# Optimization experiments

Hardware: AMD Instinct MI355X
Metric: run time of the kernel (lower is better)

The kernel has to match this reference:

```python
"""Hybrid decoder layer with parallel head groups (Hymba-style integration).

One layer: RMSNorm -> a single combined input projection whose columns are split between
(A) a gated DeltaNet head group (short causal conv on q/k/v, per-head decay, chunked delta rule)
and (B) a forgetting-attention (FoX) head group (softmax attention plus a cumulative log-forget-gate
bias, swept in 128-query blocks). Both groups read the same normalised input. Their outputs are
concatenated over heads into a single output projection and added to the residual. This is followed
by RMSNorm -> SwiGLU FFN -> residual add, then a sigmoid-gated per-layer input embedding added to the
residual, and a final RMSNorm.

Inputs:  x (BATCH, SEQ, D_MODEL) float32, p (DEPTH, BATCH, SEQ, 256) float32, plus weights.
Output:  (BATCH, SEQ, D_MODEL)
"""
import jax, jax.numpy as jnp
from jax import lax
import numpy as np

D_MODEL = 1024
BATCH = 8
SEQ = 2048
DEPTH = 1

PLE_DIM = 256
MIX_WIDTH = D_MODEL
GDN_WIDTH = D_MODEL // 2
GDN_HEAD_DIM = 128
GDN_HEADS = GDN_WIDTH // GDN_HEAD_DIM
FOX_WIDTH = MIX_WIDTH - GDN_WIDTH
FOX_HEAD_DIM = 64
FOX_HEADS = FOX_WIDTH // FOX_HEAD_DIM
CONV_WIDTH = 4
CHUNK = 64
Q_BLOCK = 128
D_FF = -(-8 * D_MODEL // (3 * 256)) * 256
EPS = 1e-6

IN_SIZES = [3 * GDN_WIDTH, GDN_WIDTH, GDN_HEADS, GDN_HEADS, 3 * FOX_WIDTH, FOX_HEADS]
D_IN = sum(IN_SIZES)
IN_SPLITS = [sum(IN_SIZES[:i + 1]) for i in range(len(IN_SIZES) - 1)]


def rmsnorm(x, w):
    xf = x.astype(jnp.float32)
    y = xf * lax.rsqrt(jnp.mean(xf * xf, axis=-1, keepdims=True) + EPS)
    return (y * w.astype(jnp.float32)).astype(x.dtype)


def l2norm(x):
    return x * lax.rsqrt(jnp.sum(x * x, axis=-1, keepdims=True) + EPS)


def causal_depthwise_conv(x, w):
    c = x.shape[-1]
    return lax.conv_general_dilated(
        x, w.astype(x.dtype)[:, None, :], window_strides=(1,),
        padding=[(CONV_WIDTH - 1, 0)], dimension_numbers=('NWC', 'WIO', 'NWC'),
        feature_group_count=c)


def gated_delta_rule(q, k, v, g, beta):
    '''Chunked gated delta rule. q,k (B,S,H,dk), v (B,S,H,dv), g log-decay (B,S,H), beta (B,S,H).
    S_t = exp(g_t) (I - beta_t k_t k_t^T) S_{t-1} + beta_t k_t v_t^T ;  o_t = S_t^T q_t.'''
    b, s, h, dk = q.shape
    dv = v.shape[-1]
    n = s // CHUNK

    def chunk(t):
        return jnp.moveaxis(t.reshape((b, n, CHUNK, h) + t.shape[3:]), 3, 2)

    q = chunk(q * (dk ** -0.5))
    k, v, g, beta = chunk(k), chunk(v), chunk(g), chunk(beta)
    gc = jnp.cumsum(g, axis=-1)
    lower = jnp.tril(jnp.ones((CHUNK, CHUNK), bool))
    strict = jnp.tril(jnp.ones((CHUNK, CHUNK), bool), -1)
    diff = gc[..., :, None] - gc[..., None, :]
    decay = jnp.where(lower, jnp.exp(jnp.where(lower, diff, 0.0)), 0.0)
    kb = k * beta[..., None]
    vb = v * beta[..., None]
    kk = jnp.einsum('bnhid,bnhjd->bnhij', kb, k) * decay
    a_mat = jnp.where(strict, kk, 0.0) + jnp.eye(CHUNK, dtype=kk.dtype)
    rhs = jnp.concatenate([vb, kb * jnp.exp(gc)[..., None]], axis=-1)
    sol = lax.linalg.triangular_solve(a_mat, rhs, left_side=True, lower=True, unit_diagonal=True)
    u, w = sol[..., :dv], sol[..., dv:]
    qk = jnp.where(lower, jnp.einsum('bnhid,bnhjd->bnhij', q, k) * decay, 0.0)

    def step(state, xs):
        q_c, k_c, u_c, w_c, gc_c, qk_c = xs
        v_new = u_c - jnp.einsum('bhcd,bhde->bhce', w_c, state)
        o = (jnp.einsum('bhcd,bhde->bhce', q_c * jnp.exp(gc_c)[..., None], state)
             + jnp.einsum('bhij,bhje->bhie', qk_c, v_new))
        g_last = gc_c[..., -1]
        k_dec = k_c * jnp.exp(g_last[..., None] - gc_c)[..., None]
        state = state * jnp.exp(g_last)[..., None, None] + jnp.einsum('bhcd,bhce->bhde', k_dec, v_new)
        return state, o

    xs = tuple(jnp.moveaxis(t, 1, 0) for t in (q, k, u, w, gc, qk))
    state0 = jnp.zeros((b, h, dk, dv), jnp.float32)
    _, o = lax.scan(step, state0, xs)
    o = jnp.moveaxis(jnp.moveaxis(o, 0, 1), 2, 3)
    return o.reshape(b, s, h, dv)


def forgetting_attention(q, k, v, log_f):
    '''FoX: softmax(q.k/sqrt(d) + c_t - c_s) over s<=t, c = cumsum(log f). q,k,v (B,S,H,d), log_f (B,S,H).'''
    b, s, h, d = q.shape
    scale = d ** -0.5
    c = jnp.cumsum(log_f.astype(jnp.float32), axis=1).transpose(0, 2, 1)
    q, k, v = (t.transpose(0, 2, 1, 3) for t in (q, k, v))
    outs = []
    for blk in range(s // Q_BLOCK):
        q0, q1 = blk * Q_BLOCK, (blk + 1) * Q_BLOCK
        logits = jnp.einsum('bhqd,bhkd->bhqk', q[:, :, q0:q1], k[:, :, :q1],
                            preferred_element_type=jnp.float32) * scale
        logits = logits + c[:, :, q0:q1, None] - c[:, :, None, :q1]
        causal = jnp.arange(q0, q1)[:, None] >= jnp.arange(q1)[None, :]
        logits = jnp.where(causal, logits, -jnp.inf)
        prob = jax.nn.softmax(logits, axis=-1)
        outs.append(jnp.einsum('bhqk,bhkd->bhqd', prob.astype(v.dtype), v[:, :, :q1]))
    o = jnp.concatenate(outs, axis=2)
    return o.transpose(0, 2, 1, 3)


def setup_inputs(seed: int = 0) -> dict:
    key = jax.random.key(seed)
    ks = jax.random.split(key, 20)
    f32 = jnp.float32
    nrm = lambda k, shape, s: jax.random.normal(k, shape, f32) * s
    gain = lambda k, shape: 1.0 + 0.1 * jax.random.normal(k, shape, f32)
    dt = jnp.exp(jax.random.uniform(ks[5], (DEPTH, GDN_HEADS), f32) * (np.log(0.1) - np.log(0.001)) + np.log(0.001))
    dt_bias = dt + jnp.log(-jnp.expm1(-dt))
    return {
        'x': nrm(ks[0], (BATCH, SEQ, D_MODEL), 1.0),
        'p': nrm(ks[1], (DEPTH, BATCH, SEQ, PLE_DIM), 1.0),
        'attn_norm_w': gain(ks[2], (DEPTH, D_MODEL)),
        'w_in': nrm(ks[3], (DEPTH, D_MODEL, D_IN), D_MODEL ** -0.5),
        'conv_w': nrm(ks[4], (DEPTH, CONV_WIDTH, 3 * GDN_WIDTH), CONV_WIDTH ** -0.5),
        'a_log': jnp.log(jax.random.uniform(ks[6], (DEPTH, GDN_HEADS), f32, 1.0, 16.0)),
        'dt_bias': dt_bias,
        'gdn_norm_w': gain(ks[7], (DEPTH, GDN_HEAD_DIM)),
        'fox_f_bias': 3.0 + 0.5 * jax.random.normal(ks[8], (DEPTH, FOX_HEADS), f32),
        'w_out': nrm(ks[9], (DEPTH, MIX_WIDTH, D_MODEL), MIX_WIDTH ** -0.5),
        'ffn_norm_w': gain(ks[10], (DEPTH, D_MODEL)),
        'w_gate_up': nrm(ks[11], (DEPTH, D_MODEL, 2 * D_FF), D_MODEL ** -0.5),
        'w_down': nrm(ks[12], (DEPTH, D_FF, D_MODEL), D_FF ** -0.5),
        'ple_norm_w': gain(ks[13], (DEPTH, D_MODEL)),
        'w_ple_gate': nrm(ks[14], (DEPTH, D_MODEL, D_MODEL), D_MODEL ** -0.5),
        'w_ple_proj': nrm(ks[15], (DEPTH, PLE_DIM, D_MODEL), PLE_DIM ** -0.5),
        'final_norm_w': gain(ks[16], (D_MODEL,)),
    }


def reference(x, p, attn_norm_w, w_in, conv_w, a_log, dt_bias, gdn_norm_w, fox_f_bias, w_out,
              ffn_norm_w, w_gate_up, w_down, ple_norm_w, w_ple_gate, w_ple_proj, final_norm_w):
    b, s, _ = x.shape
    f32 = jnp.float32
    h = x
    for i in range(DEPTH):
        xn = rmsnorm(h, attn_norm_w[i])
        proj = xn @ w_in[i]
        g_qkv, g_z, g_a, g_b, f_qkv, f_f = jnp.split(proj, IN_SPLITS, axis=-1)

        g_qkv = jax.nn.silu(causal_depthwise_conv(g_qkv, conv_w[i])).astype(f32)
        gq, gk, gv = jnp.split(g_qkv.reshape(b, s, 3 * GDN_HEADS, GDN_HEAD_DIM), 3, axis=2)
        gq, gk = l2norm(gq), l2norm(gk)
        beta = jax.nn.sigmoid(g_b.astype(f32))
        g_decay = -jnp.exp(a_log[i].astype(f32)) * jax.nn.softplus(g_a.astype(f32) + dt_bias[i].astype(f32))
        o_g = gated_delta_rule(gq, gk, gv, g_decay, beta)
        o_g = o_g * lax.rsqrt(jnp.mean(o_g * o_g, axis=-1, keepdims=True) + EPS) * gdn_norm_w[i].astype(f32)
        o_g = o_g * jax.nn.silu(g_z.astype(f32)).reshape(b, s, GDN_HEADS, GDN_HEAD_DIM)
        o_g = o_g.reshape(b, s, GDN_WIDTH).astype(h.dtype)

        fq, fk, fv = jnp.split(f_qkv.reshape(b, s, 3 * FOX_HEADS, FOX_HEAD_DIM), 3, axis=2)
        log_f = jax.nn.log_sigmoid(f_f.astype(f32) + fox_f_bias[i].astype(f32))
        o_f = forgetting_attention(fq, fk, fv, log_f).reshape(b, s, FOX_WIDTH).astype(h.dtype)

        h = h + jnp.concatenate([o_g, o_f], axis=-1) @ w_out[i]

        hn = rmsnorm(h, ffn_norm_w[i])
        gate, up = jnp.split(hn @ w_gate_up[i], 2, axis=-1)
        h = h + (jax.nn.silu(gate) * up) @ w_down[i]

        ple_gate = jax.nn.sigmoid(rmsnorm(h, ple_norm_w[i]) @ w_ple_gate[i])
        h = h + ple_gate * (p[i] @ w_ple_proj[i])
    return rmsnorm(h, final_norm_w)
```

## Files before the change

### kernel.hip

```cpp
#include <hip/hip_runtime.h>
#include <hip/hip_cooperative_groups.h>
#include <cstdio>
#include <cstdint>
namespace cg = cooperative_groups;

typedef unsigned short u16;
typedef __attribute__((ext_vector_type(8))) short bf16x8;
typedef __attribute__((ext_vector_type(4))) float f32x4;

#define NTOK 16384
#define SEQ 2048
#define DM 1024
#define DFF 2816
#define PROJW 3072
#define NIN_PAD 3712
#define EPSV 1e-6f
#define NPHASE 10
#define SMEM_MAIN 71680

struct P {
  const float *x, *p, *attn_norm_w, *w_in, *conv_w, *a_log, *dt_bias, *gdn_norm_w, *fox_f_bias, *w_out,
      *ffn_norm_w, *w_gate_up, *w_down, *ple_norm_w, *w_ple_gate, *w_ple_proj, *final_norm_w;
  float* h;
  u16 *wt_in, *wt_out, *wt_gu, *wt_down, *wt_pg, *wt_pp;
  u16 *actA;
  u16 *pb;
  u16 *proj;
  u16 *vt;
  float *gates;
  float *cf;
  u16 *gM, *gC;
  u16 *gQ, *gO;
  u16 *gS;
  float *gdl;
  unsigned *counters;
  unsigned *bar;
  u16 *hb;
  float *rss;
};

typedef __attribute__((ext_vector_type(2))) float f32x2_t;
typedef __attribute__((ext_vector_type(2))) __bf16 bf16x2_t;
__device__ __forceinline__ u16 f2bf(float f) { return __builtin_bit_cast(u16, (__bf16)f); }
__device__ __forceinline__ float bf2f(u16 h) { return __uint_as_float(((unsigned)h) << 16); }
__device__ __forceinline__ unsigned pack2(float a, float b) {
  f32x2_t f = {a, b};
  return __builtin_bit_cast(unsigned, __builtin_convertvector(f, bf16x2_t));
}
__device__ __forceinline__ float siluf(float v) { return v / (1.f + __expf(-v)); }
__device__ __forceinline__ float sigmoidf_(float v) { return 1.f / (1.f + __expf(-v)); }
__device__ __forceinline__ f32x4 mfma16(bf16x8 a, bf16x8 b, f32x4 c) {
  return __builtin_amdgcn_mfma_f32_16x16x32_bf16(a, b, c, 0, 0, 0);
}
#define LDS_FENCE() asm volatile("s_waitcnt lgkmcnt(0)" ::: "memory")

__device__ __forceinline__ int colmap(int kind, int nn) {
  if (kind == 0) {
    if (nn < 2048) return nn;
    if (nn < 3584) return nn + 8;
    if (nn < 3588) return 2048 + (nn - 3584);
    if (nn < 3592) return 2052 + (nn - 3588);
    if (nn < 3600) return nn;
    return -1;
  } else if (kind == 2) {
    int i = nn >> 7, wc = (nn >> 6) & 1, u = (nn >> 5) & 1, j = nn & 31;
    return u * DFF + 64 * i + 32 * wc + j;
  }
  return nn;
}

__device__ void transpose_item(const float* __restrict__ src, int ldsrc, u16* __restrict__ dst, int K,
                               int kt, int nt, int kind, float* tile, const float* __restrict__ kscale = nullptr) {
  int tid = threadIdx.x;
  asm volatile("" : "+v"(tid));
  const int c = tid & 63, r0 = tid >> 6;
  const int ncol = colmap(kind, nt * 64 + c);
#pragma unroll 4
  for (int i = 0; i < 16; i++) {
    int r = r0 + 4 * i;
    float v = (ncol >= 0) ? src[(size_t)(kt * 64 + r) * ldsrc + ncol] : 0.f;
    if (kscale) v *= kscale[kt * 64 + r];
    tile[r * 65 + c] = v;
  }
  __syncthreads();
#pragma unroll 4
  for (int i = 0; i < 16; i++) {
    int rn = r0 + 4 * i;
    dst[(size_t)(nt * 64 + rn) * K + kt * 64 + c] = f2bf(tile[c * 65 + rn]);
  }
  __syncthreads();
}

__device__ __forceinline__ void rmsnorm_row(const float* src, const float* __restrict__ w,
                                            u16* dstb, float* dstf, int row) {
  const int lane = threadIdx.x & 63;
  float4 v[4];
  float ss = 0.f;
#pragma unroll
  for (int i = 0; i < 4; i++) {
    v[i] = *(const float4*)&src[(size_t)row * DM + i * 256 + lane * 4];
    ss += v[i].x * v[i].x + v[i].y * v[i].y + v[i].z * v[i].z + v[i].w * v[i].w;
  }
#pragma unroll
  for (int off = 32; off >= 1; off >>= 1) ss += __shfl_xor(ss, off);
  const float r = rsqrtf(ss * (1.f / DM) + EPSV);
#pragma unroll
  for (int i = 0; i < 4; i++) {
    const int col = i * 256 + lane * 4;
    float4 wv = *(const float4*)&w[col];
    float y0 = v[i].x * r * wv.x, y1 = v[i].y * r * wv.y, y2 = v[i].z * r * wv.z, y3 = v[i].w * r * wv.w;
    if (dstb) {
      uint2 o; o.x = pack2(y0, y1); o.y = pack2(y2, y3);
      *(uint2*)&dstb[(size_t)row * DM + col] = o;
    } else {
      *(float4*)&dstf[(size_t)row * DM + col] = make_float4(y0, y1, y2, y3);
    }
  }
}

__device__ void phase_prep(const P& p, unsigned char* smem) {
  float* tile = (float*)smem;
  if (blockIdx.x == 0 && threadIdx.x < 16) p.counters[threadIdx.x] = 0u;
  for (int i = blockIdx.x * 256 + threadIdx.x; i < 3 * NTOK; i += gridDim.x * 256) p.rss[i] = 0.f;
  for (int it = blockIdx.x; it < 16 * 58; it += gridDim.x) transpose_item(p.w_in, 3600, p.wt_in, 1024, it % 16, it / 16, 0, tile);
  const int wave = threadIdx.x >> 6, lane = threadIdx.x & 63;
  for (int rb = blockIdx.x; rb < NTOK / 4; rb += gridDim.x) {
    const int row = rb * 4 + wave;
    rmsnorm_row(p.x, p.attn_norm_w, p.actA, nullptr, row);
    float4 pv = *(const float4*)&p.p[(size_t)row * 256 + lane * 4];
    uint2 o; o.x = pack2(pv.x, pv.y); o.y = pack2(pv.z, pv.w);
    *(uint2*)&p.pb[(size_t)row * 256 + lane * 4] = o;
  }
}

__device__ void phase_rmsnorm(const float* src, const float* w, u16* dstb, float* dstf) {
  const int wave = threadIdx.x >> 6;
  for (int rb = blockIdx.x; rb < NTOK / 4; rb += gridDim.x) rmsnorm_row(src, w, dstb, dstf, rb * 4 + wave);
}

__device__ void phase_final(const P& p) {
  const int wave = threadIdx.x >> 6, lane = threadIdx.x & 63;
  for (int rb = blockIdx.x; rb < NTOK / 4; rb += gridDim.x) {
    const int row = rb * 4 + wave;
    const float r = rsqrtf(p.rss[2 * NTOK + row] * (1.f / DM) + EPSV);
#pragma unroll
    for (int i = 0; i < 4; i++) {
      const int col = i * 256 + lane * 4;
      float4 v = *(const float4*)&p.h[(size_t)row * DM + col];
      const float4 wv = *(const float4*)&p.final_norm_w[col];
      v.x *= r * wv.x; v.y *= r * wv.y; v.z *= r * wv.z; v.w *= r * wv.w;
      *(float4*)&p.h[(size_t)row * DM + col] = v;
    }
  }
}

#define GK 64
struct GemmSmem { u16 a[2][128 * GK]; u16 b[2][128 * GK]; };

template <bool SWAP>
__device__ __forceinline__ void gemm_tile(const u16* __restrict__ A, int lda, const u16* __restrict__ Bt, int ldb,
                                          int K, int m0, int n0, GemmSmem& s, f32x4 (&acc)[4][4]) {
  int tid = threadIdx.x;
  asm volatile("" : "+v"(tid));
  const int lane = tid & 63, wave = tid >> 6;
  const int wr = wave >> 1, wc = wave & 1;
  const int l15 = lane & 15, g = lane >> 4;
  const int nk = K / GK;
  const int drow = 8 * wave + (lane >> 3);
  const int dchunk = (lane & 7) ^ ((4 * (wave & 1) + (lane >> 4)) & 7);
  const u16* Ap = A + (size_t)(m0 + drow) * lda + dchunk * 8;
  const u16* Bp = Bt + (size_t)(n0 + drow) * ldb + dchunk * 8;
  const size_t sa = (size_t)32 * lda, sb = (size_t)32 * ldb;
#define G_DMA(bufi, koff) do { \
    _Pragma("unroll") for (int _i = 0; _i < 4; _i++) { \
      __builtin_amdgcn_global_load_lds((const unsigned*)(Ap + _i * sa + (koff)), (unsigned*)&s.a[bufi][(32 * _i + 8 * wave) * GK], 16, 0, 0); \
      __builtin_amdgcn_global_load_lds((const unsigned*)(Bp + _i * sb + (koff)), (unsigned*)&s.b[bufi][(32 * _i + 8 * wave) * GK], 16, 0, 0); \
    } } while (0)
  const int fo0 = l15 * GK + ((g ^ (l15 >> 1)) * 8);
  const int fo1 = l15 * GK + (((4 + g) ^ (l15 >> 1)) * 8);
  G_DMA(0, 0);
  asm volatile("s_waitcnt vmcnt(0)" ::: "memory");
  __builtin_amdgcn_s_barrier();
  asm volatile("" ::: "memory");
  for (int kt = 0; kt < nk; kt++) {
    const int buf = kt & 1;
    if (kt + 1 < nk) { if (buf) G_DMA(0, (kt + 1) * GK); else G_DMA(1, (kt + 1) * GK); }
    const u16* sa_ = &s.a[buf][(wr * 64) * GK];
    const u16* sb_ = &s.b[buf][(wc * 64) * GK];
#pragma unroll
    for (int ks = 0; ks < 2; ks++) {
      const int fo = ks ? fo1 : fo0;
      bf16x8 af[4], bfr[4];
#pragma unroll
      for (int mi = 0; mi < 4; mi++) af[mi] = *(const bf16x8*)&sa_[mi * 16 * GK + fo];
#pragma unroll
      for (int ni = 0; ni < 4; ni++) bfr[ni] = *(const bf16x8*)&sb_[ni * 16 * GK + fo];
#pragma unroll
      for (int mi = 0; mi < 4; mi++)
#pragma unroll
        for (int ni = 0; ni < 4; ni++) acc[mi][ni] = SWAP ? mfma16(bfr[ni], af[mi], acc[mi][ni]) : mfma16(af[mi], bfr[ni], acc[mi][ni]);
    }
    asm volatile("s_waitcnt vmcnt(0) lgkmcnt(0)" ::: "memory");
    __builtin_amdgcn_s_barrier();
    asm volatile("" ::: "memory");
  }
}

#define ZERO_ACC(acc) _Pragma("unroll") for (int _i = 0; _i < 4; _i++) _Pragma("unroll") for (int _j = 0; _j < 4; _j++) acc[_i][_j] = (f32x4){0.f, 0.f, 0.f, 0.f};

__device__ __forceinline__ void row_sumsq_add(f32x4 (&sq)[4][4], float* rss, int row0, int l15, int g) {
#pragma unroll
  for (int mi = 0; mi < 4; mi++) {
    float v = 0.f;
#pragma unroll
    for (int ni = 0; ni < 4; ni++) v += (sq[mi][ni][0] + sq[mi][ni][1]) + (sq[mi][ni][2] + sq[mi][ni][3]);
    v += __shfl_xor(v, 16);
    v += __shfl_xor(v, 32);
    if (g == 0) atomicAdd(&rss[row0 + mi * 16 + l15], v);
  }
}

__device__ void phase_inproj(const P& p, unsigned char* smem) {
  GemmSmem& s = *(GemmSmem*)smem;
  const int lane = threadIdx.x & 63, wave = threadIdx.x >> 6, wr = wave >> 1, wc = wave & 1, l15 = lane & 15, g = lane >> 4;
  const int ntiles = 128 * 29;
  for (int tl = blockIdx.x; tl < ntiles; tl += gridDim.x) {
    const int mt = tl & 127, nt = tl >> 7;
    const int m0 = mt * 128, n0 = nt * 128;
    f32x4 acc[4][4];
    ZERO_ACC(acc);
    if (nt >= 24 && nt < 28) {
      gemm_tile<false>(p.actA, DM, p.wt_in, DM, DM, m0, n0, s, acc);
#pragma unroll
      for (int mi = 0; mi < 4; mi++)
#pragma unroll
        for (int ni = 0; ni < 4; ni++) {
          const int rowb = m0 + wr * 64 + mi * 16 + g * 4;
          const int col = n0 + wc * 64 + ni * 16 + l15;
          const int cc = col - 3072, hh = cc >> 6, d = cc & 63;
          const int b = rowb >> 11, sq = rowb & 2047;
          uint2 o; o.x = pack2(acc[mi][ni][0], acc[mi][ni][1]); o.y = pack2(acc[mi][ni][2], acc[mi][ni][3]);
          *(uint2*)&p.vt[((size_t)((b * 8 + hh) * 64 + d)) * SEQ + sq] = o;
        }
    } else {
      gemm_tile<true>(p.actA, DM, p.wt_in, DM, DM, m0, n0, s, acc);
#pragma unroll
      for (int mi = 0; mi < 4; mi++)
#pragma unroll
        for (int ni = 0; ni < 4; ni++) {
          const int row = m0 + wr * 64 + mi * 16 + l15;
          const int col = n0 + wc * 64 + ni * 16 + g * 4;
          if (nt < 24) {
            uint2 o; o.x = pack2(acc[mi][ni][0], acc[mi][ni][1]); o.y = pack2(acc[mi][ni][2], acc[mi][ni][3]);
            *(uint2*)&p.proj[(size_t)row * PROJW + col] = o;
          } else if (col < 3600) {
            *(float4*)&p.gates[(size_t)row * 16 + (col - 3584)] = make_float4(acc[mi][ni][0], acc[mi][ni][1], acc[mi][ni][2], acc[mi][ni][3]);
          }
        }
    }
  }
}

__device__ void phase_outproj(const P& p, unsigned char* smem) {
  GemmSmem& s = *(GemmSmem*)smem;
  const int lane = threadIdx.x & 63, wave = threadIdx.x >> 6, wr = wave >> 1, wc = wave & 1, l15 = lane & 15, g = lane >> 4;
  for (int tl = blockIdx.x; tl < 128 * 8; tl += gridDim.x) {
    const int mt = tl & 127, nt = tl >> 7;
    const int m0 = mt * 128, n0 = nt * 128;
    f32x4 acc[4][4];
    ZERO_ACC(acc);
    gemm_tile<true>(p.actA, DM, p.wt_out, DM, DM, m0, n0, s, acc);
#pragma unroll
    for (int mi = 0; mi < 4; mi++)
#pragma unroll
      for (int ni = 0; ni < 4; ni++) {
        const size_t idx = (size_t)(m0 + wr * 64 + mi * 16 + l15) * DM + n0 + wc * 64 + ni * 16 + g * 4;
        const float4 xv = *(const float4*)&p.x[idx];
        const float h0 = xv.x + acc[mi][ni][0], h1 = xv.y + acc[mi][ni][1], h2 = xv.z + acc[mi][ni][2], h3 = xv.w + acc[mi][ni][3];
        *(float4*)&p.h[idx] = make_float4(h0, h1, h2, h3);
        uint2 o; o.x = pack2(h0, h1); o.y = pack2(h2, h3);
        *(uint2*)&p.hb[idx] = o;
        acc[mi][ni] = (f32x4){h0 * h0, h1 * h1, h2 * h2, h3 * h3};
      }
    row_sumsq_add(acc, p.rss, m0 + wr * 64, l15, g);
  }
}

__device__ void phase_gateup(const P& p, unsigned char* smem) {
  GemmSmem& s = *(GemmSmem*)smem;
  u16* act = p.proj;
  const int lane = threadIdx.x & 63, wave = threadIdx.x >> 6, wr = wave >> 1, wc = wave & 1, l15 = lane & 15, g = lane >> 4;
  for (int tl = blockIdx.x; tl < 128 * 44; tl += gridDim.x) {
    const int mt = tl & 127, nt = tl >> 7;
    const int m0 = mt * 128, n0 = nt * 128;
    f32x4 acc[4][4];
    ZERO_ACC(acc);
    gemm_tile<true>(p.hb, DM, p.wt_gu, DM, DM, m0, n0, s, acc);
#pragma unroll
    for (int mi = 0; mi < 4; mi++) {
      const int row = m0 + wr * 64 + mi * 16 + l15;
      const float rs = rsqrtf(p.rss[row] * (1.f / DM) + EPSV);
#pragma unroll
      for (int ni = 0; ni < 2; ni++) {
        const int col = 64 * nt + 32 * wc + 16 * ni + g * 4;
        float v[4];
#pragma unroll
        for (int r = 0; r < 4; r++) v[r] = siluf(acc[mi][ni][r] * rs) * (acc[mi][ni + 2][r] * rs);
        uint2 o; o.x = pack2(v[0], v[1]); o.y = pack2(v[2], v[3]);
        *(uint2*)&act[(size_t)row * DFF + col] = o;
      }
    }
  }
}

__device__ void phase_down(const P& p, unsigned char* smem) {
  GemmSmem& s = *(GemmSmem*)smem;
  const u16* act = p.proj;
  const int lane = threadIdx.x & 63, wave = threadIdx.x >> 6, wr = wave >> 1, wc = wave & 1, l15 = lane & 15, g = lane >> 4;
  for (int tl = blockIdx.x; tl < 128 * 8; tl += gridDim.x) {
    const int mt = tl & 127, nt = tl >> 7;
    const int m0 = mt * 128, n0 = nt * 128;
    f32x4 acc[4][4];
    ZERO_ACC(acc);
    gemm_tile<true>(act, DFF, p.wt_down, DFF, DFF, m0, n0, s, acc);
#pragma unroll
    for (int mi = 0; mi < 4; mi++)
#pragma unroll
      for (int ni = 0; ni < 4; ni++) {
        const size_t idx = (size_t)(m0 + wr * 64 + mi * 16 + l15) * DM + n0 + wc * 64 + ni * 16 + g * 4;
        const float4 hv = *(const float4*)&p.h[idx];
        const float h0 = hv.x + acc[mi][ni][0], h1 = hv.y + acc[mi][ni][1], h2 = hv.z + acc[mi][ni][2], h3 = hv.w + acc[mi][ni][3];
        *(float4*)&p.h[idx] = make_float4(h0, h1, h2, h3);
        uint2 o; o.x = pack2(h0, h1); o.y = pack2(h2, h3);
        *(uint2*)&p.actA[idx] = o;
        acc[mi][ni] = (f32x4){h0 * h0, h1 * h1, h2 * h2, h3 * h3};
      }
    row_sumsq_add(acc, p.rss + NTOK, m0 + wr * 64, l15, g);
  }
}

__device__ void phase_ple(const P& p, unsigned char* smem) {
  GemmSmem& s = *(GemmSmem*)smem;
  const int lane = threadIdx.x & 63, wave = threadIdx.x >> 6, wr = wave >> 1, wc = wave & 1, l15 = lane & 15, g = lane >> 4;
  for (int tl = blockIdx.x; tl < 128 * 8; tl += gridDim.x) {
    const int mt = tl & 127, nt = tl >> 7;
    const int m0 = mt * 128, n0 = nt * 128;
    f32x4 acc[4][4], acc2[4][4];
    ZERO_ACC(acc);
    gemm_tile<true>(p.actA, DM, p.wt_pg, DM, DM, m0, n0, s, acc);
#pragma unroll
    for (int mi = 0; mi < 4; mi++) {
      const float rs = rsqrtf(p.rss[NTOK + m0 + wr * 64 + mi * 16 + l15] * (1.f / DM) + EPSV);
#pragma unroll
      for (int ni = 0; ni < 4; ni++)
#pragma unroll
        for (int r = 0; r < 4; r++) acc[mi][ni][r] = sigmoidf_(acc[mi][ni][r] * rs);
    }
    ZERO_ACC(acc2);
    gemm_tile<true>(p.pb, 256, p.wt_pp, 256, 256, m0, n0, s, acc2);
#pragma unroll
    for (int mi = 0; mi < 4; mi++)
#pragma unroll
      for (int ni = 0; ni < 4; ni++) {
        const size_t idx = (size_t)(m0 + wr * 64 + mi * 16 + l15) * DM + n0 + wc * 64 + ni * 16 + g * 4;
        const float4 hv = *(const float4*)&p.h[idx];
        const float h0 = hv.x + acc[mi][ni][0] * acc2[mi][ni][0], h1 = hv.y + acc[mi][ni][1] * acc2[mi][ni][1];
        const float h2 = hv.z + acc[mi][ni][2] * acc2[mi][ni][2], h3 = hv.w + acc[mi][ni][3] * acc2[mi][ni][3];
        *(float4*)&p.h[idx] = make_float4(h0, h1, h2, h3);
        acc2[mi][ni] = (f32x4){h0 * h0, h1 * h1, h2 * h2, h3 * h3};
      }
    row_sumsq_add(acc2, p.rss + 2 * NTOK, m0 + wr * 64, l15, g);
  }
}

#define QLD 136
#define KLD 72
struct GdnSmem {
  u16 qb[64 * QLD];
  u16 kn[64 * QLD];
  u16 vb[64 * QLD];
  float Am[64 * 64];
  float gc[64], beta[64], be[64];
};
static_assert(offsetof(GdnSmem, kn) == 17408 && offsetof(GdnSmem, vb) == 34816 && offsetof(GdnSmem, Am) == 52224, "layout");

__device__ __forceinline__ void unpack8(const uint4& v, float (&f)[8]) {
  f[0] = bf2f((u16)(v.x & 0xffffu)); f[1] = bf2f((u16)(v.x >> 16));
  f[2] = bf2f((u16)(v.y & 0xffffu)); f[3] = bf2f((u16)(v.y >> 16));
  f[4] = bf2f((u16)(v.z & 0xffffu)); f[5] = bf2f((u16)(v.z >> 16));
  f[6] = bf2f((u16)(v.w & 0xffffu)); f[7] = bf2f((u16)(v.w >> 16));
// ... 274 lines not shown
  float run = 0.f;
#pragma unroll
  for (int i = 0; i < 8; i++) {
    const int t = b * SEQ + tid * 8 + i;
    const float xx = p.gates[(size_t)t * 16 + 8 + hf] + bias;
    const float ls = fminf(xx, 0.f) - log1pf(__expf(-fabsf(xx)));
    run += ls;
    v[i] = run;
  }
  float tot = run;
#pragma unroll
  for (int off = 1; off < 64; off <<= 1) {
    float nb = __shfl_up(tot, off);
    if (lane >= off) tot += nb;
  }
  __syncthreads();
  if (lane == 63) red[wave] = tot;
  __syncthreads();
  float base = tot - run;
  for (int w = 0; w < wave; w++) base += red[w];
#pragma unroll
  for (int i = 0; i < 8; i++) p.cf[(size_t)bhf * SEQ + tid * 8 + i] = v[i] + base;
}

__device__ void phase_gdnprep(const P& p, unsigned char* smem) {
  GdnSmem& s = *(GdnSmem*)smem;
  for (int u = blockIdx.x; u < 1024 + 64; u += gridDim.x) {
    if (u < 1024) gdn_unit(p, u, s);
    else { __syncthreads(); fox_cumsum_unit(p, u - 1024, (float*)smem); }
  }
}

#define SLD 136
#define NSCAN 128
struct ScanSmem { u16 st[2][32 * SLD]; };
struct ScanSet { bf16x8 mf[2][4]; uint2 ci[2][2]; float dl; };

__device__ __forceinline__ void scan_load(const P& p, int unit, int eq, int w, int l15, int g, ScanSet& z) {
  int la = (32 * w + l15) * 128 + 8 * g, lc = (32 * eq + l15) * 128 + 32 * w + 4 * g;
  asm volatile("" : "+v"(la), "+v"(lc));
  const u16* gM = p.gM + (size_t)unit * 16384;
  const u16* gC = p.gC + (size_t)unit * 16384;
#pragma unroll
  for (int md = 0; md < 2; md++)
#pragma unroll
    for (int ks = 0; ks < 4; ks++) z.mf[md][ks] = *(const bf16x8*)&gM[la + md * 16 * 128 + ks * 32];
#pragma unroll
  for (int md = 0; md < 2; md++)
#pragma unroll
    for (int ne = 0; ne < 2; ne++) z.ci[md][ne] = *(const uint2*)&gC[lc + ne * 16 * 128 + md * 16];
  z.dl = p.gdl[unit];
}

__device__ __forceinline__ void scan_step(const P& p, int unit, int n, int eq, int w, int l15, int g, ScanSmem& s,
                                          f32x4 (&st)[2][2], const ScanSet& z) {
  const u16* Sb = s.st[n & 1];
  u16* Sn = s.st[(n & 1) ^ 1];
#pragma unroll
  for (int md = 0; md < 2; md++)
#pragma unroll
    for (int ne = 0; ne < 2; ne++) {
      float c[4];
      unpack4(z.ci[md][ne], c);
      st[md][ne][0] = st[md][ne][0] * z.dl + c[0];
      st[md][ne][1] = st[md][ne][1] * z.dl + c[1];
      st[md][ne][2] = st[md][ne][2] * z.dl + c[2];
      st[md][ne][3] = st[md][ne][3] * z.dl + c[3];
    }
  if (n > 0) {
    int lb = l15 * SLD + 8 * g;
    asm volatile("" : "+v"(lb));
#pragma unroll
    for (int ne = 0; ne < 2; ne++) {
#pragma unroll
      for (int ks = 0; ks < 4; ks++) {
        const bf16x8 bs = *(const bf16x8*)&Sb[lb + 16 * ne * SLD + ks * 32];
        st[0][ne] = mfma16(z.mf[0][ks], bs, st[0][ne]);
        st[1][ne] = mfma16(z.mf[1][ks], bs, st[1][ne]);
      }
    }
  }
  if (n + 1 < 32) {
    u16* gS = p.gS + (size_t)(unit + 1) * 16384;
    int lsl = l15 * SLD + 32 * w + 4 * g, lsg = (32 * eq + l15) * 128 + 32 * w + 4 * g;
    asm volatile("" : "+v"(lsl), "+v"(lsg));
#pragma unroll
    for (int md = 0; md < 2; md++)
#pragma unroll
      for (int ne = 0; ne < 2; ne++) {
        uint2 o; o.x = pack2(st[md][ne][0], st[md][ne][1]); o.y = pack2(st[md][ne][2], st[md][ne][3]);
        *(uint2*)&Sn[lsl + 16 * ne * SLD + 16 * md] = o;
        *(uint2*)&gS[lsg + 16 * ne * 128 + 16 * md] = o;
      }
  }
  asm volatile("s_waitcnt lgkmcnt(0)" ::: "memory");
  __builtin_amdgcn_s_barrier();
  asm volatile("" ::: "memory");
}

__device__ void scan_unit(const P& p, int item, ScanSmem& s) {
  int tid = threadIdx.x;
  asm volatile("" : "+v"(tid));
  const int lane = tid & 63, w = tid >> 6;
  const int l15 = lane & 15, g = lane >> 4;
  const int bh = item >> 2, eq = item & 3;
  const int u0 = bh * 32;
  f32x4 st[2][2];
#pragma unroll
  for (int md = 0; md < 2; md++)
#pragma unroll
    for (int ne = 0; ne < 2; ne++) st[md][ne] = (f32x4){0.f, 0.f, 0.f, 0.f};
  ScanSet z0, z1, z2, z3;
  scan_load(p, u0 + 0, eq, w, l15, g, z0);
  scan_load(p, u0 + 1, eq, w, l15, g, z1);
  scan_load(p, u0 + 2, eq, w, l15, g, z2);
#pragma unroll 1
  for (int n = 0; n < 32; n += 4) {
    scan_load(p, u0 + n + 3, eq, w, l15, g, z3);
    scan_step(p, u0 + n, n, eq, w, l15, g, s, st, z0);
    if (n + 4 < 32) scan_load(p, u0 + n + 4, eq, w, l15, g, z0);
    scan_step(p, u0 + n + 1, n + 1, eq, w, l15, g, s, st, z1);
    if (n + 4 < 32) scan_load(p, u0 + n + 5, eq, w, l15, g, z1);
    scan_step(p, u0 + n + 2, n + 2, eq, w, l15, g, s, st, z2);
    if (n + 4 < 32) scan_load(p, u0 + n + 6, eq, w, l15, g, z2);
    scan_step(p, u0 + n + 3, n + 3, eq, w, l15, g, s, st, z3);
  }
}

#define OLD 136
struct GoutSmem { float ssq[4][64]; u16 ob[64 * OLD]; };

__device__ void gout_unit(const P& p, int unit, GoutSmem& s) {
  const int tid = threadIdx.x, lane = tid & 63, w = tid >> 6;
  const int l15 = lane & 15, g = lane >> 4;
  const int bh = unit >> 5, n = unit & 31;
  const int b = bh >> 2, h = bh & 3;
  const u16* gQ = p.gQ + (size_t)unit * 8192;
  const u16* gO = p.gO + (size_t)unit * 8192;
  const u16* gS = p.gS + (size_t)unit * 16384;
  f32x4 o[4][2];
#pragma unroll
  for (int mc = 0; mc < 4; mc++)
#pragma unroll
    for (int ne = 0; ne < 2; ne++) {
      float c[4];
      unpack4(*(const uint2*)&gO[(32 * w + 16 * ne + l15) * 64 + 16 * mc + 4 * g], c);
      o[mc][ne] = (f32x4){c[0], c[1], c[2], c[3]};
    }
  if (n > 0) {
    bf16x8 bs[2][4];
#pragma unroll
    for (int ne = 0; ne < 2; ne++)
#pragma unroll
      for (int ks = 0; ks < 4; ks++) bs[ne][ks] = *(const bf16x8*)&gS[(32 * w + 16 * ne + l15) * 128 + ks * 32 + 8 * g];
#pragma unroll
    for (int mc = 0; mc < 4; mc++) {
#pragma unroll
      for (int ks = 0; ks < 4; ks++) {
        const bf16x8 aq = *(const bf16x8*)&gQ[(16 * mc + l15) * 128 + ks * 32 + 8 * g];
        o[mc][0] = mfma16(aq, bs[0][ks], o[mc][0]);
        o[mc][1] = mfma16(aq, bs[1][ks], o[mc][1]);
      }
    }
  }
  const float gnw0 = p.gdn_norm_w[32 * w + l15], gnw1 = p.gdn_norm_w[32 * w + 16 + l15];
  __syncthreads();
#pragma unroll
  for (int mc = 0; mc < 4; mc++)
#pragma unroll
    for (int r = 0; r < 4; r++) {
      float sq = o[mc][0][r] * o[mc][0][r] + o[mc][1][r] * o[mc][1][r];
#pragma unroll
      for (int off = 1; off < 16; off <<= 1) sq += __shfl_xor(sq, off);
      if (l15 == 0) s.ssq[w][16 * mc + 4 * g + r] = sq;
    }
  __syncthreads();
#pragma unroll
  for (int mc = 0; mc < 4; mc++)
#pragma unroll
// ... 263 lines not shown
    }
  }
  __syncthreads();
}

__global__ void __launch_bounds__(256, 2) mega(P p, int lo, int hi) {
  __shared__ __attribute__((aligned(16))) unsigned char smem[SMEM_MAIN + 32];
  cg::grid_group grid = cg::this_grid();
  uint4* xbw = (uint4*)(smem + SMEM_MAIN);
  if (threadIdx.x == 0) *xbw = make_uint4(0u, 0u, 0u, 0u);
  __syncthreads();
  XcdBarrier xb = xcd_barrier_post(p.bar, (volatile LAS unsigned*)xbw);
  if (hi < 0) grid.sync();
#define SEAM(k) if (lo <= k && k + 1 < hi) xcd_barrier(xb);
#if !defined(ONLY) || ONLY == 0
  if (lo <= 0 && 0 < hi) phase_prep(p, smem);
#endif
  SEAM(0)
#if !defined(ONLY) || ONLY == 1
  if (lo <= 1 && 1 < hi) phase_inproj(p, smem);
#endif
  SEAM(1)
#if !defined(ONLY) || ONLY == 2
  if (lo <= 2 && 2 < hi) phase_gdnprep(p, smem);
#endif
  SEAM(2)
#if !defined(ONLY) || ONLY == 3
  if (lo <= 3 && 3 < hi) phase_mixer(p, smem, 0);
#endif
  SEAM(3)
#if !defined(ONLY) || ONLY == 4
  if (lo <= 4 && 4 < hi) phase_gout(p, smem);
#endif
  SEAM(4)
#if !defined(ONLY) || ONLY == 5
  if (lo <= 5 && 5 < hi) phase_outproj(p, smem);
#endif
  SEAM(5)
#if !defined(ONLY) || ONLY == 6
  if (lo <= 6 && 6 < hi) phase_gateup(p, smem);
#endif
  SEAM(6)
#if !defined(ONLY) || ONLY == 7
  if (lo <= 7 && 7 < hi) phase_down(p, smem);
#endif
  SEAM(7)
#if !defined(ONLY) || ONLY == 8
  if (lo <= 8 && 8 < hi) phase_ple(p, smem);
#endif
  SEAM(8)
  if (lo <= 9 && 9 < hi) phase_final(p);
}

static_assert(sizeof(GemmSmem) <= SMEM_MAIN && sizeof(GdnSmem) <= SMEM_MAIN && sizeof(ScanSmem) <= SMEM_MAIN &&
              sizeof(GoutSmem) <= SMEM_MAIN && sizeof(AttnSmem) <= SMEM_MAIN && 64 * 65 * 4 <= SMEM_MAIN, "smem");

extern "C" void kernel_launch(void* const* d_in, const int* in_sizes, int n_in, void* d_out, int out_size,
                              void* d_ws, size_t ws_size, hipStream_t stream) {
  static int grid_blocks = 0;
  if (!grid_blocks) {
    int dev = 0, cus = 0, per_cu = 0;
    hipGetDevice(&dev);
    hipDeviceGetAttribute(&cus, hipDeviceAttributeMultiprocessorCount, dev);
    hipOccupancyMaxActiveBlocksPerMultiprocessor(&per_cu, mega, 256, 0);
    if (per_cu > 2) per_cu = 2;
    if (per_cu < 1) per_cu = 1;
    grid_blocks = cus * per_cu;
  }
  P p{};
  const float* const* in = (const float* const*)d_in;
  p.x = in[0]; p.p = in[1]; p.attn_norm_w = in[2]; p.w_in = in[3]; p.conv_w = in[4]; p.a_log = in[5];
  p.dt_bias = in[6]; p.gdn_norm_w = in[7]; p.fox_f_bias = in[8]; p.w_out = in[9]; p.ffn_norm_w = in[10];
  p.w_gate_up = in[11]; p.w_down = in[12]; p.ple_norm_w = in[13]; p.w_ple_gate = in[14]; p.w_ple_proj = in[15];
  p.final_norm_w = in[16];
  p.h = (float*)d_out;
  unsigned char* ws = (unsigned char*)d_ws;
  size_t off = 0;
  auto take = [&](size_t bytes) { unsigned char* r = ws + off; off += (bytes + 255) & ~(size_t)255; return r; };
  p.counters = (unsigned*)take(256);
  p.bar = (unsigned*)take(XCD_BAR_WORDS * 4);
  p.wt_in = (u16*)take((size_t)NIN_PAD * 1024 * 2);
  p.wt_out = (u16*)take((size_t)1024 * 1024 * 2);
  p.wt_gu = (u16*)take((size_t)2 * DFF * 1024 * 2);
  p.wt_down = (u16*)take((size_t)1024 * DFF * 2);
  p.wt_pg = (u16*)take((size_t)1024 * 1024 * 2);
  p.wt_pp = (u16*)take((size_t)1024 * 256 * 2);
  p.actA = (u16*)take((size_t)NTOK * 1024 * 2);
  p.pb = (u16*)take((size_t)NTOK * 256 * 2);
  p.proj = (u16*)take((size_t)NTOK * PROJW * 2);
  p.vt = (u16*)take((size_t)64 * 64 * SEQ * 2);
  p.gates = (float*)take((size_t)NTOK * 16 * 4);
  p.cf = (float*)take((size_t)64 * SEQ * 4);
  p.gM = (u16*)take((size_t)1024 * 16384 * 2);
  p.gC = (u16*)take((size_t)1024 * 16384 * 2);
  p.gdl = (float*)take(1024 * 4);
  p.rss = (float*)take((size_t)3 * NTOK * 4);
  p.hb = p.gM;
  if (off > ws_size) fprintf(stderr, "workspace too small: need %zu have %zu\n", off, ws_size);
  u16* ob = (u16*)d_out;
  p.gS = ob;
  p.gQ = ob + (size_t)1024 * 16384;
  p.gO = ob + (size_t)1024 * 16384 + (size_t)1024 * 8192;
  hipMemsetAsync(p.bar, 0, XCD_BAR_WORDS * 4, stream);
  int lo = 0, hi = NPHASE;
  void* args[] = {&p, &lo, &hi};
  hipError_t e = hipLaunchCooperativeKernel((void*)mega, dim3(grid_blocks), dim3(256), args, 0, stream);
  if (e != hipSuccess) fprintf(stderr, "cooperative launch failed: %s (grid %d)\n", hipGetErrorString(e), grid_blocks);
// ... 2 lines not shown
```

Before: 1.128 ms.

## Use 256x128 triple-buffered GEMM tiles, batch prep rows, prefetch scan inputs

```diff
diff --git a/kernel.hip b/kernel.hip
--- a/kernel.hip
+++ b/kernel.hip
@@ -16,7 +16,7 @@
 #define NIN_PAD 3712
 #define EPSV 1e-6f
 #define NPHASE 10
-#define SMEM_MAIN 71680
+#define SMEM_MAIN 73728
 
 struct P {
   const float *x, *p, *attn_norm_w, *w_in, *conv_w, *a_log, *dt_bias, *gdn_norm_w, *fox_f_bias, *w_out,
@@ -75,15 +75,20 @@
   asm volatile("" : "+v"(tid));
   const int c = tid & 63, r0 = tid >> 6;
   const int ncol = colmap(kind, nt * 64 + c);
-#pragma unroll 4
+  float tv[16];
+#pragma unroll
   for (int i = 0; i < 16; i++) {
     int r = r0 + 4 * i;
-    float v = (ncol >= 0) ? src[(size_t)(kt * 64 + r) * ldsrc + ncol] : 0.f;
-    if (kscale) v *= kscale[kt * 64 + r];
-    tile[r * 65 + c] = v;
-  }
-  __syncthreads();
-#pragma unroll 4
+    tv[i] = (ncol >= 0) ? src[(size_t)(kt * 64 + r) * ldsrc + ncol] : 0.f;
+  }
+  if (kscale) {
+#pragma unroll
+    for (int i = 0; i < 16; i++) tv[i] *= kscale[kt * 64 + r0 + 4 * i];
+  }
+#pragma unroll
+  for (int i = 0; i < 16; i++) tile[(r0 + 4 * i) * 65 + c] = tv[i];
+  __syncthreads();
+#pragma unroll 8
   for (int i = 0; i < 16; i++) {
     int rn = r0 + 4 * i;
     dst[(size_t)(nt * 64 + rn) * K + kt * 64 + c] = f2bf(tile[c * 65 + rn]);
@@ -124,12 +129,39 @@
   for (int i = blockIdx.x * 256 + threadIdx.x; i < 3 * NTOK; i += gridDim.x * 256) p.rss[i] = 0.f;
   for (int it = blockIdx.x; it < 16 * 58; it += gridDim.x) transpose_item(p.w_in, 3600, p.wt_in, 1024, it % 16, it / 16, 0, tile);
   const int wave = threadIdx.x >> 6, lane = threadIdx.x & 63;
-  for (int rb = blockIdx.x; rb < NTOK / 4; rb += gridDim.x) {
-    const int row = rb * 4 + wave;
-    rmsnorm_row(p.x, p.attn_norm_w, p.actA, nullptr, row);
-    float4 pv = *(const float4*)&p.p[(size_t)row * 256 + lane * 4];
-    uint2 o; o.x = pack2(pv.x, pv.y); o.y = pack2(pv.z, pv.w);
+  for (int rb = blockIdx.x; rb < NTOK / 8; rb += gridDim.x) {
+    const int row = rb * 8 + wave * 2;
+    float4 v0[4], v1[4];
+#pragma unroll
+    for (int i = 0; i < 4; i++) {
+      v0[i] = *(const float4*)&p.x[(size_t)row * DM + i * 256 + lane * 4];
+      v1[i] = *(const float4*)&p.x[(size_t)(row + 1) * DM + i * 256 + lane * 4];
+    }
+    const float4 pv0 = *(const float4*)&p.p[(size_t)row * 256 + lane * 4];
+    const float4 pv1 = *(const float4*)&p.p[(size_t)(row + 1) * 256 + lane * 4];
+    float s0 = 0.f, s1 = 0.f;
+#pragma unroll
+    for (int i = 0; i < 4; i++) {
+      s0 += v0[i].x * v0[i].x + v0[i].y * v0[i].y + v0[i].z * v0[i].z + v0[i].w * v0[i].w;
+      s1 += v1[i].x * v1[i].x + v1[i].y * v1[i].y + v1[i].z * v1[i].z + v1[i].w * v1[i].w;
+    }
+#pragma unroll
+    for (int off = 32; off >= 1; off >>= 1) { s0 += __shfl_xor(s0, off); s1 += __shfl_xor(s1, off); }
+    const float r0 = rsqrtf(s0 * (1.f / DM) + EPSV), r1 = rsqrtf(s1 * (1.f / DM) + EPSV);
+#pragma unroll
+    for (int i = 0; i < 4; i++) {
+      const int col = i * 256 + lane * 4;
+      const float4 wv = *(const float4*)&p.attn_norm_w[col];
+      uint2 o;
+      o.x = pack2(v0[i].x * r0 * wv.x, v0[i].y * r0 * wv.y); o.y = pack2(v0[i].z * r0 * wv.z, v0[i].w * r0 * wv.w);
+      *(uint2*)&p.actA[(size_t)row * DM + col] = o;
+      o.x = pack2(v1[i].x * r1 * wv.x, v1[i].y * r1 * wv.y); o.y = pack2(v1[i].z * r1 * wv.z, v1[i].w * r1 * wv.w);
+      *(uint2*)&p.actA[(size_t)(row + 1) * DM + col] = o;
+    }
+    uint2 o; o.x = pack2(pv0.x, pv0.y); o.y = pack2(pv0.z, pv0.w);
     *(uint2*)&p.pb[(size_t)row * 256 + lane * 4] = o;
+    o.x = pack2(pv1.x, pv1.y); o.y = pack2(pv1.z, pv1.w);
+    *(uint2*)&p.pb[(size_t)(row + 1) * 256 + lane * 4] = o;
   }
 }
 
@@ -206,11 +238,68 @@
   }
 }
 
+
+#define G2K 32
+struct Gemm2Smem { u16 a[3][256 * G2K]; u16 b[3][128 * G2K]; };
+
+template <bool SWAP>
+__device__ __forceinline__ void gemm256(const u16* __restrict__ A, int lda, const u16* __restrict__ Bt, int ldb,
+                                        int K, int m0, int n0, Gemm2Smem& s, f32x4 (&acc)[8][4]) {
+  int tid = threadIdx.x;
+  asm volatile("" : "+v"(tid));
+  const int lane = tid & 63, wave = tid >> 6;
+  const int wr = wave >> 1, wc = wave & 1;
+  const int l15 = lane & 15, g = lane >> 4;
+  const int nk = K / G2K;
+  const int drow = 16 * wave + (lane >> 2);
+  const int dchunk = (lane & 3) ^ g;
+  const u16* Ap = A + (size_t)(m0 + drow) * lda + dchunk * 8;
+  const u16* Bp = Bt + (size_t)(n0 + drow) * ldb + dchunk * 8;
+  const size_t sa = (size_t)64 * lda, sb = (size_t)64 * ldb;
+#define G2_DMA(st, koff) do { \
+    _Pragma("unroll") for (int _i = 0; _i < 4; _i++) \
+      __builtin_amdgcn_global_load_lds((const unsigned*)(Ap + _i * sa + (koff)), (unsigned*)&s.a[st][(64 * _i + 16 * wave) * G2K], 16, 0, 0); \
+    _Pragma("unroll") for (int _i = 0; _i < 2; _i++) \
+      __builtin_amdgcn_global_load_lds((const unsigned*)(Bp + _i * sb + (koff)), (unsigned*)&s.b[st][(64 * _i + 16 * wave) * G2K], 16, 0, 0); \
+  } while (0)
+  const int fo = l15 * G2K + ((g ^ ((l15 >> 2) & 3)) * 8);
+  asm volatile("s_waitcnt lgkmcnt(0)" ::: "memory");
+  __builtin_amdgcn_s_barrier();
+  asm volatile("" ::: "memory");
+  G2_DMA(0, 0);
+  if (nk > 1) G2_DMA(1, G2K);
+  int st = 0;
+  for (int kt = 0; kt < nk; kt++) {
+    if (kt + 1 < nk) asm volatile("s_waitcnt vmcnt(6)" ::: "memory");
+    else asm volatile("s_waitcnt vmcnt(0)" ::: "memory");
+    __builtin_amdgcn_s_barrier();
+    asm volatile("" ::: "memory");
+    if (kt + 2 < nk) {
+      const int st2 = (st >= 1) ? st - 1 : 2;
+      if (st2 == 0) G2_DMA(0, (kt + 2) * G2K); else if (st2 == 1) G2_DMA(1, (kt + 2) * G2K); else G2_DMA(2, (kt + 2) * G2K);
+    }
+    const u16* sa_ = &s.a[0][0] + st * (256 * G2K) + (wr * 128) * G2K + fo;
+    const u16* sb_ = &s.b[0][0] + st * (128 * G2K) + (wc * 64) * G2K + fo;
+    bf16x8 af[8], bfr[4];
+#pragma unroll
+    for (int mi = 0; mi < 8; mi++) af[mi] = *(const bf16x8*)&sa_[mi * 16 * G2K];
+#pragma unroll
+    for (int ni = 0; ni < 4; ni++) bfr[ni] = *(const bf16x8*)&sb_[ni * 16 * G2K];
+#pragma unroll
+    for (int mi = 0; mi < 8; mi++)
+#pragma unroll
+      for (int ni = 0; ni < 4; ni++) acc[mi][ni] = SWAP ? mfma16(bfr[ni], af[mi], acc[mi][ni]) : mfma16(af[mi], bfr[ni], acc[mi][ni]);
+    st = (st == 2) ? 0 : st + 1;
+  }
+}
+#define ZERO_ACC8(acc) _Pragma("unroll") for (int _i = 0; _i < 8; _i++) _Pragma("unroll") for (int _j = 0; _j < 4; _j++) acc[_i][_j] = (f32x4){0.f, 0.f, 0.f, 0.f};
+
 #define ZERO_ACC(acc) _Pragma("unroll") for (int _i = 0; _i < 4; _i++) _Pragma("unroll") for (int _j = 0; _j < 4; _j++) acc[_i][_j] = (f32x4){0.f, 0.f, 0.f, 0.f};
 
-__device__ __forceinline__ void row_sumsq_add(f32x4 (&sq)[4][4], float* rss, int row0, int l15, int g) {
-#pragma unroll
-  for (int mi = 0; mi < 4; mi++) {
+template <int NMI>
+__device__ __forceinline__ void row_sumsq_add(f32x4 (&sq)[NMI][4], float* rss, int row0, int l15, int g) {
+#pragma unroll
+  for (int mi = 0; mi < NMI; mi++) {
     float v = 0.f;
 #pragma unroll
     for (int ni = 0; ni < 4; ni++) v += (sq[mi][ni][0] + sq[mi][ni][1]) + (sq[mi][ni][2] + sq[mi][ni][3]);
@@ -221,21 +310,21 @@
 }
 
 __device__ void phase_inproj(const P& p, unsigned char* smem) {
-  GemmSmem& s = *(GemmSmem*)smem;
+  Gemm2Smem& s = *(Gemm2Smem*)smem;
   const int lane = threadIdx.x & 63, wave = threadIdx.x >> 6, wr = wave >> 1, wc = wave & 1, l15 = lane & 15, g = lane >> 4;
-  const int ntiles = 128 * 29;
+  const int ntiles = 64 * 29;
   for (int tl = blockIdx.x; tl < ntiles; tl += gridDim.x) {
-    const int mt = tl & 127, nt = tl >> 7;
-    const int m0 = mt * 128, n0 = nt * 128;
-    f32x4 acc[4][4];
-    ZERO_ACC(acc);
+    const int mt = tl & 63, nt = tl >> 6;
+    const int m0 = mt * 256, n0 = nt * 128;
+    f32x4 acc[8][4];
+    ZERO_ACC8(acc);
     if (nt >= 24 && nt < 28) {
-      gemm_tile<false>(p.actA, DM, p.wt_in, DM, DM, m0, n0, s, acc);
-#pragma unroll
-      for (int mi = 0; mi < 4; mi++)
+      gemm256<false>(p.actA, DM, p.wt_in, DM, DM, m0, n0, s, acc);
+#pragma unroll
+      for (int mi = 0; mi < 8; mi++)
 #pragma unroll
         for (int ni = 0; ni < 4; ni++) {
-          const int rowb = m0 + wr * 64 + mi * 16 + g * 4;
+          const int rowb = m0 + wr * 128 + mi * 16 + g * 4;
           const int col = n0 + wc * 64 + ni * 16 + l15;
           const int cc = col - 3072, hh = cc >> 6, d = cc & 63;
           const int b = rowb >> 11, sq = rowb & 2047;
@@ -243,12 +332,12 @@
           *(uint2*)&p.vt[((size_t)((b * 8 + hh) * 64 + d)) * SEQ + sq] = o;
         }
     } else {
-      gemm_tile<true>(p.actA, DM, p.wt_in, DM, DM, m0, n0, s, acc);
-#pragma unroll
-      for (int mi = 0; mi < 4; mi++)
+      gemm256<true>(p.actA, DM, p.wt_in, DM, DM, m0, n0, s, acc);
+#pragma unroll
+      for (int mi = 0; mi < 8; mi++)
 #pragma unroll
         for (int ni = 0; ni < 4; ni++) {
-          const int row = m0 + wr * 64 + mi * 16 + l15;
+          const int row = m0 + wr * 128 + mi * 16 + l15;
           const int col = n0 + wc * 64 + ni * 16 + g * 4;
           if (nt < 24) {
             uint2 o; o.x = pack2(acc[mi][ni][0], acc[mi][ni][1]); o.y = pack2(acc[mi][ni][2], acc[mi][ni][3]);
@@ -262,19 +351,19 @@
 }
 
 __device__ void phase_outproj(const P& p, unsigned char* smem) {
-  GemmSmem& s = *(GemmSmem*)smem;
+  Gemm2Smem& s = *(Gemm2Smem*)smem;
   const int lane = threadIdx.x & 63, wave = threadIdx.x >> 6, wr = wave >> 1, wc = wave & 1, l15 = lane & 15, g = lane >> 4;
-  for (int tl = blockIdx.x; tl < 128 * 8; tl += gridDim.x) {
-    const int mt = tl & 127, nt = tl >> 7;
-    const int m0 = mt * 128, n0 = nt * 128;
-    f32x4 acc[4][4];
-    ZERO_ACC(acc);
-    gemm_tile<true>(p.actA, DM, p.wt_out, DM, DM, m0, n0, s, acc);
-#pragma unroll
-    for (int mi = 0; mi < 4; mi++)
+  for (int tl = blockIdx.x; tl < 64 * 8; tl += gridDim.x) {
+    const int mt = tl & 63, nt = tl >> 6;
+    const int m0 = mt * 256, n0 = nt * 128;
+    f32x4 acc[8][4];
+    ZERO_ACC8(acc);
+    gemm256<true>(p.actA, DM, p.wt_out, DM, DM, m0, n0, s, acc);
+#pragma unroll
+    for (int mi = 0; mi < 8; mi++)
 #pragma unroll
       for (int ni = 0; ni < 4; ni++) {
-        const size_t idx = (size_t)(m0 + wr * 64 + mi * 16 + l15) * DM + n0 + wc * 64 + ni * 16 + g * 4;
+        const size_t idx = (size_t)(m0 + wr * 128 + mi * 16 + l15) * DM + n0 + wc * 64 + ni * 16 + g * 4;
         const float4 xv = *(const float4*)&p.x[idx];
         const float h0 = xv.x + acc[mi][ni][0], h1 = xv.y + acc[mi][ni][1], h2 = xv.z + acc[mi][ni][2], h3 = xv.w + acc[mi][ni][3];
         *(float4*)&p.h[idx] = make_float4(h0, h1, h2, h3);
@@ -282,23 +371,23 @@
         *(uint2*)&p.hb[idx] = o;
         acc[mi][ni] = (f32x4){h0 * h0, h1 * h1, h2 * h2, h3 * h3};
       }
-    row_sumsq_add(acc, p.rss, m0 + wr * 64, l15, g);
+    row_sumsq_add(acc, p.rss, m0 + wr * 128, l15, g);
   }
 }
 
 __device__ void phase_gateup(const P& p, unsigned char* smem) {
-  GemmSmem& s = *(GemmSmem*)smem;
+  Gemm2Smem& s = *(Gemm2Smem*)smem;
   u16* act = p.proj;
   const int lane = threadIdx.x & 63, wave = threadIdx.x >> 6, wr = wave >> 1, wc = wave & 1, l15 = lane & 15, g = lane >> 4;
-  for (int tl = blockIdx.x; tl < 128 * 44; tl += gridDim.x) {
-    const int mt = tl & 127, nt = tl >> 7;
-    const int m0 = mt * 128, n0 = nt * 128;
-    f32x4 acc[4][4];
-    ZERO_ACC(acc);
-    gemm_tile<true>(p.hb, DM, p.wt_gu, DM, DM, m0, n0, s, acc);
-#pragma unroll
-    for (int mi = 0; mi < 4; mi++) {
-      const int row = m0 + wr * 64 + mi * 16 + l15;
+  for (int tl = blockIdx.x; tl < 64 * 44; tl += gridDim.x) {
+    const int mt = tl & 63, nt = tl >> 6;
+    const int m0 = mt * 256, n0 = nt * 128;
+    f32x4 acc[8][4];
+    ZERO_ACC8(acc);
+    gemm256<true>(p.hb, DM, p.wt_gu, DM, DM, m0, n0, s, acc);
+#pragma unroll
+    for (int mi = 0; mi < 8; mi++) {
+      const int row = m0 + wr * 128 + mi * 16 + l15;
       const float rs = rsqrtf(p.rss[row] * (1.f / DM) + EPSV);
 #pragma unroll
       for (int ni = 0; ni < 2; ni++) {
@@ -314,20 +403,20 @@
 }
 
 __device__ void phase_down(const P& p, unsigned char* smem) {
-  GemmSmem& s = *(GemmSmem*)smem;
+  Gemm2Smem& s = *(Gemm2Smem*)smem;
   const u16* act = p.proj;
   const int lane = threadIdx.x & 63, wave = threadIdx.x >> 6, wr = wave >> 1, wc = wave & 1, l15 = lane & 15, g = lane >> 4;
-  for (int tl = blockIdx.x; tl < 128 * 8; tl += gridDim.x) {
-    const int mt = tl & 127, nt = tl >> 7;
-    const int m0 = mt * 128, n0 = nt * 128;
-    f32x4 acc[4][4];
-    ZERO_ACC(acc);
-    gemm_tile<true>(act, DFF, p.wt_down, DFF, DFF, m0, n0, s, acc);
-#pragma unroll
-    for (int mi = 0; mi < 4; mi++)
+  for (int tl = blockIdx.x; tl < 64 * 8; tl += gridDim.x) {
+    const int mt = tl & 63, nt = tl >> 6;
+    const int m0 = mt * 256, n0 = nt * 128;
+    f32x4 acc[8][4];
+    ZERO_ACC8(acc);
+    gemm256<true>(act, DFF, p.wt_down, DFF, DFF, m0, n0, s, acc);
+#pragma unroll
+    for (int mi = 0; mi < 8; mi++)
 #pragma unroll
       for (int ni = 0; ni < 4; ni++) {
-        const size_t idx = (size_t)(m0 + wr * 64 + mi * 16 + l15) * DM + n0 + wc * 64 + ni * 16 + g * 4;
+        const size_t idx = (size_t)(m0 + wr * 128 + mi * 16 + l15) * DM + n0 + wc * 64 + ni * 16 + g * 4;
         const float4 hv = *(const float4*)&p.h[idx];
         const float h0 = hv.x + acc[mi][ni][0], h1 = hv.y + acc[mi][ni][1], h2 = hv.z + acc[mi][ni][2], h3 = hv.w + acc[mi][ni][3];
         *(float4*)&p.h[idx] = make_float4(h0, h1, h2, h3);
@@ -335,7 +424,7 @@
         *(uint2*)&p.actA[idx] = o;
         acc[mi][ni] = (f32x4){h0 * h0, h1 * h1, h2 * h2, h3 * h3};
       }
-    row_sumsq_add(acc, p.rss + NTOK, m0 + wr * 64, l15, g);
+    row_sumsq_add(acc, p.rss + NTOK, m0 + wr * 128, l15, g);
   }
 }
 
@@ -716,6 +805,15 @@
   z.dl = p.gdl[unit];
 }
 
+__device__ __forceinline__ unsigned scan_touch(const P& p, int unit, int lane) {
+  unsigned v = 0u;
+  if (lane < 16) {
+    const u16* base = (lane < 8) ? (p.gM + (size_t)unit * 16384) : (p.gC + (size_t)unit * 16384);
+    v = *(const unsigned*)(base + (lane & 7) * 2048);
+  }
+  return v;
+}
+
 __device__ __forceinline__ void scan_step(const P& p, int unit, int n, int eq, int w, int l15, int g, ScanSmem& s,
                                           f32x4 (&st)[2][2], const ScanSet& z) {
   const u16* Sb = s.st[n & 1];
@@ -778,8 +876,16 @@
   scan_load(p, u0 + 0, eq, w, l15, g, z0);
   scan_load(p, u0 + 1, eq, w, l15, g, z1);
   scan_load(p, u0 + 2, eq, w, l15, g, z2);
+  unsigned tacc = 0u, tprev = 0u;
+  __builtin_amdgcn_s_setprio(3);
 #pragma unroll 1
   for (int n = 0; n < 32; n += 4) {
+    tacc += tprev;
+    tprev = 0u;
+    if (n + 8 < 32) {
+      tprev = scan_touch(p, u0 + n + 8, lane) + scan_touch(p, u0 + n + 9, lane) + scan_touch(p, u0 + n + 10, lane) +
+              scan_touch(p, u0 + n + 11, lane);
+    }
     scan_load(p, u0 + n + 3, eq, w, l15, g, z3);
     scan_step(p, u0 + n, n, eq, w, l15, g, s, st, z0);
     if (n + 4 < 32) scan_load(p, u0 + n + 4, eq, w, l15, g, z0);
@@ -789,6 +895,8 @@
     if (n + 4 < 32) scan_load(p, u0 + n + 6, eq, w, l15, g, z2);
     scan_step(p, u0 + n + 3, n + 3, eq, w, l15, g, s, st, z3);
   }
+  __builtin_amdgcn_s_setprio(0);
+  asm volatile("" :: "v"(tacc));
 }
 
 #define OLD 136
@@ -1158,7 +1266,7 @@
   if (lo <= 9 && 9 < hi) phase_final(p);
 }
 
-static_assert(sizeof(GemmSmem) <= SMEM_MAIN && sizeof(GdnSmem) <= SMEM_MAIN && sizeof(ScanSmem) <= SMEM_MAIN &&
+static_assert(sizeof(GemmSmem) <= SMEM_MAIN && sizeof(Gemm2Smem) <= SMEM_MAIN && sizeof(GdnSmem) <= SMEM_MAIN && sizeof(ScanSmem) <= SMEM_MAIN &&
               sizeof(GoutSmem) <= SMEM_MAIN && sizeof(AttnSmem) <= SMEM_MAIN && 64 * 65 * 4 <= SMEM_MAIN, "smem");
 
 extern "C" void kernel_launch(void* const* d_in, const int* in_sizes, int n_in, void* d_out, int out_size,
```

New measurement: 1.089 ms. 3.5% less time.
